# Kernel tuning notes

Measured on AMD Instinct MI355X. Metric: run time of the kernel, lower is better.

## Reference

```python
"""One inference step of a hybrid streaming encoder trunk (DEPTH layers), two request groups sharing all weights.

Layer (pre-RMSNorm, plain residual adds):
  x += 1/2 * SwiGLU_1(RMSNorm(x))
  h  = RMSNorm(x);  z = h @ w_in  (one combined input projection, columns split among head groups)
     head group A (4 heads x 128): HGRN2 gated linear recurrence with state expansion, chunkwise form
     head group B (4 heads x 128): causal chunked spatial gating unit (gMLP), 128-position chunks
  x += concat(o_A, o_B) @ w_out   (one output projection)
  x += 1/2 * SwiGLU_2(RMSNorm(x))
final RMSNorm.

Inputs:
  x_prompt   (BATCH, SEQ, D_MODEL)          first SEQ frames of BATCH new streams, positions 0..SEQ-1
  x_sample   (DEC_BATCH, DEC_SEQ, D_MODEL)   next frames of running streams, positions PAST_LEN..PAST_LEN+DEC_SEQ-1
  state_hgrn (DEPTH, DEC_BATCH, N_HGRN_HEADS, HGRN_HEAD_DIM, HGRN_HEAD_DIM)  carried HGRN2 matrix state
  weights (see setup_inputs)
Outputs (tuple):
  y_prompt            (BATCH, SEQ, D_MODEL)
  y_sample            (DEC_BATCH, DEC_SEQ, D_MODEL)
  state_hgrn_prompt   (DEPTH, BATCH, N_HGRN_HEADS, HGRN_HEAD_DIM, HGRN_HEAD_DIM)     final HGRN2 state of the prompt streams
  state_hgrn_sample   (DEPTH, DEC_BATCH, N_HGRN_HEADS, HGRN_HEAD_DIM, HGRN_HEAD_DIM) updated HGRN2 state of the sample streams
  state_sgu_v_sample  (DEPTH, DEC_BATCH, DEC_SEQ, D_SGU)  normalised v rows of the new (partial) 128-position chunk
"""
import jax, jax.numpy as jnp
from jax import lax

D_MODEL = 1024
BATCH = 32
SEQ = 2048
DEPTH = 4
DEC_BATCH = 32
DEC_SEQ = 64

CHUNK = 64
D_MIX = D_MODEL
D_HGRN = D_MIX // 2
N_HGRN_HEADS = 4
HGRN_HEAD_DIM = D_HGRN // N_HGRN_HEADS
D_SGU = D_MIX - D_HGRN
N_SGU_HEADS = 4
SGU_HEAD_DIM = D_SGU // N_SGU_HEADS
SGU_CHUNK = 128
D_FF = 2816
FFN_RESIDUAL_WEIGHT = 0.5
D_IN = 4 * D_HGRN + 2 * D_SGU
EPS = 1e-6


def rms_norm(x, g):
    x32 = x.astype(jnp.float32)
    y = x32 * lax.rsqrt(jnp.mean(x32 * x32, axis=-1, keepdims=True) + EPS)
    return (y * g.astype(jnp.float32)).astype(x.dtype)


def swiglu(x, w1, w3, w2):
    return (jax.nn.silu(x @ w1) * (x @ w3)) @ w2


def layer_lower_bounds(lb_logits):
    p = jax.nn.softmax(lb_logits.astype(jnp.float32), axis=0)
    return jnp.cumsum(p, axis=0) - p[0:1]


def gla_block_step(S, blk):
    q, k, v, logf = blk
    c = q.shape[2]
    b = jnp.cumsum(logf, axis=2)
    o_inter = jnp.einsum('bhtk,bhkv->bhtv', q * jnp.exp(b), S)
    mask = jnp.tril(jnp.ones((c, c), dtype=bool))[:, :, None]
    diff = b[:, :, :, None, :] - b[:, :, None, :, :]
    decay = jnp.exp(jnp.where(mask, diff, -jnp.inf))
    att = jnp.einsum('bhtk,bhtsk,bhsk->bhts', q, decay, k)
    o = o_inter + jnp.einsum('bhts,bhsv->bhtv', att, v)
    b_last = b[:, :, -1, :]
    S_new = jnp.exp(b_last)[..., None] * S + jnp.einsum(
        'bhsk,bhsv->bhkv', k * jnp.exp(b_last[:, :, None, :] - b), v)
    return S_new, o


def hgrn2_mixer(zq, zf, zi, zg, lb, out_gain, S0):
    B, L, _ = zq.shape
    H, Dh = N_HGRN_HEADS, HGRN_HEAD_DIM
    heads = lambda t: t.astype(jnp.float32).reshape(B, L, H, Dh)
    q = jax.nn.silu(heads(zq)) * (Dh ** -0.5)
    f = lb.reshape(H, Dh) + (1.0 - lb.reshape(H, Dh)) * jax.nn.sigmoid(heads(zf))
    logf = jnp.log(f)
    k = 1.0 - f
    v = heads(zi)
    c = min(L, CHUNK)
    n = L // c
    to_blocks = lambda t: t.reshape(B, n, c, H, Dh).transpose(1, 0, 3, 2, 4)
    S_fin, o = lax.scan(gla_block_step, S0, (to_blocks(q), to_blocks(k), to_blocks(v), to_blocks(logf)))
    o = o.transpose(1, 0, 3, 2, 4).reshape(B, L, H, Dh)
    o = o * lax.rsqrt(jnp.mean(o * o, axis=-1, keepdims=True) + EPS) * out_gain.astype(jnp.float32).reshape(H, Dh)
    o = o * jax.nn.silu(heads(zg))
    return o.reshape(B, L, D_HGRN).astype(zq.dtype), S_fin


def sgu_mixer(zu, zv, ln_g, ln_b, w_s, b_s):
    B, L, _ = zu.shape
    Hs, Ch = N_SGU_HEADS, SGU_HEAD_DIM
    c = min(L, SGU_CHUNK)
    n = L // c
    u = jax.nn.gelu(zu).reshape(B, L, Hs, Ch)
    v = jax.nn.gelu(zv).astype(jnp.float32).reshape(B, L, Hs, Ch)
    mu = jnp.mean(v, axis=-1, keepdims=True)
    var = jnp.mean(jnp.square(v - mu), axis=-1, keepdims=True)
    vn = (v - mu) * lax.rsqrt(var + EPS) * ln_g.astype(jnp.float32).reshape(Hs, Ch) \
        + ln_b.astype(jnp.float32).reshape(Hs, Ch)
    vn = vn.astype(zu.dtype)
    ws = jnp.tril(w_s[:, :c, :c])
    mixed = jnp.einsum('hts,bnshd->bnthd', ws, vn.reshape(B, n, c, Hs, Ch)) \
        + b_s[:, :c].T[None, None, :, :, None]
    out = u * mixed.reshape(B, L, Hs, Ch)
    return out.reshape(B, L, D_SGU), vn.reshape(B, L, D_SGU)


def trunk(x, S0_stack, lbs, norm_ffn1, ffn1_w1, ffn1_w3, ffn1_w2, norm_mix, w_in, hgrn_out_norm,
          sgu_ln_g, sgu_ln_b, sgu_w_s, sgu_b_s, w_out, norm_ffn2, ffn2_w1, ffn2_w3, ffn2_w2, final_norm):
    states, vrows = [], []
    cuts = [D_HGRN, 2 * D_HGRN, 3 * D_HGRN, 4 * D_HGRN, 4 * D_HGRN + D_SGU]
    for l in range(DEPTH):
        x = x + FFN_RESIDUAL_WEIGHT * swiglu(rms_norm(x, norm_ffn1[l]), ffn1_w1[l], ffn1_w3[l], ffn1_w2[l])
        h = rms_norm(x, norm_mix[l])
        zq, zf, zi, zg, zu, zv = jnp.split(h @ w_in[l], cuts, axis=-1)
        o_a, S = hgrn2_mixer(zq, zf, zi, zg, lbs[l], hgrn_out_norm[l], S0_stack[l].astype(jnp.float32))
        o_b, vn = sgu_mixer(zu, zv, sgu_ln_g[l], sgu_ln_b[l], sgu_w_s[l], sgu_b_s[l])
        x = x + jnp.concatenate([o_a, o_b.astype(o_a.dtype)], axis=-1) @ w_out[l]
        x = x + FFN_RESIDUAL_WEIGHT * swiglu(rms_norm(x, norm_ffn2[l]), ffn2_w1[l], ffn2_w3[l], ffn2_w2[l])
        states.append(S)
        vrows.append(vn)
    return rms_norm(x, final_norm), jnp.stack(states), jnp.stack(vrows)


def setup_inputs(seed: int = 0) -> dict:
    key = jax.random.key(seed)
    ks = jax.random.split(key, 24)
    f32 = jnp.float32
    nrm = lambda k, shape, s: jax.random.normal(k, shape, f32) * s
    gain = lambda k, shape: 1.0 + 0.02 * jax.random.normal(k, shape, f32)
    return {
        "x_prompt": nrm(ks[0], (BATCH, SEQ, D_MODEL), 1.0),
        "x_sample": nrm(ks[1], (DEC_BATCH, DEC_SEQ, D_MODEL), 1.0),
        "state_hgrn": nrm(ks[2], (DEPTH, DEC_BATCH, N_HGRN_HEADS, HGRN_HEAD_DIM, HGRN_HEAD_DIM), 0.5),
        "lb_logits": nrm(ks[3], (DEPTH, D_HGRN), 1.0),
        "norm_ffn1": gain(ks[4], (DEPTH, D_MODEL)),
        "ffn1_w1": nrm(ks[5], (DEPTH, D_MODEL, D_FF), D_MODEL ** -0.5),
        "ffn1_w3": nrm(ks[6], (DEPTH, D_MODEL, D_FF), D_MODEL ** -0.5),
        "ffn1_w2": nrm(ks[7], (DEPTH, D_FF, D_MODEL), D_FF ** -0.5),
        "norm_mix": gain(ks[8], (DEPTH, D_MODEL)),
        "w_in": nrm(ks[9], (DEPTH, D_MODEL, D_IN), D_MODEL ** -0.5),
        "hgrn_out_norm": gain(ks[10], (DEPTH, D_HGRN)),
        "sgu_ln_g": gain(ks[11], (DEPTH, D_SGU)),
        "sgu_ln_b": nrm(ks[12], (DEPTH, D_SGU), 0.02),
        "sgu_w_s": nrm(ks[13], (DEPTH, N_SGU_HEADS, SGU_CHUNK, SGU_CHUNK), SGU_CHUNK ** -0.5),
        "sgu_b_s": gain(ks[14], (DEPTH, N_SGU_HEADS, SGU_CHUNK)),
        "w_out": nrm(ks[15], (DEPTH, D_MIX, D_MODEL), D_MIX ** -0.5),
        "norm_ffn2": gain(ks[16], (DEPTH, D_MODEL)),
        "ffn2_w1": nrm(ks[17], (DEPTH, D_MODEL, D_FF), D_MODEL ** -0.5),
        "ffn2_w3": nrm(ks[18], (DEPTH, D_MODEL, D_FF), D_MODEL ** -0.5),
        "ffn2_w2": nrm(ks[19], (DEPTH, D_FF, D_MODEL), D_FF ** -0.5),
        "final_norm": gain(ks[20], (D_MODEL,)),
    }


def reference(x_prompt, x_sample, state_hgrn, lb_logits, norm_ffn1, ffn1_w1, ffn1_w3, ffn1_w2, norm_mix,
              w_in, hgrn_out_norm, sgu_ln_g, sgu_ln_b, sgu_w_s, sgu_b_s, w_out, norm_ffn2, ffn2_w1,
              ffn2_w3, ffn2_w2, final_norm):
    lbs = layer_lower_bounds(lb_logits)
    weights = (norm_ffn1, ffn1_w1, ffn1_w3, ffn1_w2, norm_mix, w_in, hgrn_out_norm, sgu_ln_g, sgu_ln_b,
               sgu_w_s, sgu_b_s, w_out, norm_ffn2, ffn2_w1, ffn2_w3, ffn2_w2, final_norm)
    zeros = jnp.zeros((DEPTH, x_prompt.shape[0], N_HGRN_HEADS, HGRN_HEAD_DIM, HGRN_HEAD_DIM), jnp.float32)
    y_prompt, s_prompt, _ = trunk(x_prompt, zeros, lbs, *weights)
    y_sample, s_sample, v_sample = trunk(x_sample, state_hgrn, lbs, *weights)
    state_hgrn_prompt = s_prompt.astype(x_prompt.dtype)
    state_hgrn_sample = s_sample.astype(state_hgrn.dtype)
    state_sgu_v_sample = v_sample.astype(x_sample.dtype)
    return (y_prompt, y_sample, state_hgrn_prompt, state_hgrn_sample, state_sgu_v_sample)
```

## Files before the change

kernel.hip:

```cpp
#include <hip/hip_runtime.h>
#include <hip/hip_cooperative_groups.h>
#include <cstdio>
#include <cstdint>
namespace cg = cooperative_groups;
namespace pg8 {
#define PG8_LAS __attribute__((address_space(3)))
typedef unsigned short bf16_t;
typedef short bf16x8 __attribute__((ext_vector_type(8)));
typedef float f32x4 __attribute__((ext_vector_type(4)));
typedef unsigned u32x4 __attribute__((ext_vector_type(4)));
constexpr int BM = 256, BK = 64, HALF = 128, HTB = HALF * BK * 2  , STAGE_BYTES = 8 * HTB, NXCD = 8, WGM = 8;

__host__ __device__ __forceinline__ int lds_byte(int r, int c) { const int st = (r >> 4) * 2 + (c >> 5), rr = r & 15, cc = c & 31, ob = rr * 64 + cc * 2; return st * 1024 + (ob ^ (((ob >> 9) & 1) << 5)); }
__host__ __device__ __forceinline__ void stage_rc(int b, int& R, int& C) { const int st = b / 1024, sb = b % 1024, swz = sb ^ (((sb >> 9) & 1) << 5); R = (st >> 1) * 16 + swz / 64; C = (st & 1) * 32 + (swz % 64) / 2; }
__host__ __device__ __forceinline__ int perm32(int rho) { const int n = rho >> 4, i = rho & 15; return 8 * (i >> 2) + 4 * n + (i & 3); }

struct Unit { int pm, pn; };
struct Gemm { const bf16_t* A; const bf16_t* Bt; int M, N, K; };

struct StaticOrder {
    int nM, nN, nwg, G, c;
    __host__ __device__ void init(int M, int N, int G_, int c_) { nM = M / BM; nN = N / BM; nwg = nM * nN; G = G_; c = c_; }
    __host__ __device__ bool next(int i, Unit& u) const {
        const long L = (long)i * G + c; if (L >= nwg) return false;
// ... 80 lines not shown
                        *(f32x4*)(xr + bj * HALF + n * 16) = x;
                        ss += (x[0] * x[0] + x[1] * x[1]) + (x[2] * x[2] + x[3] * x[3]);
                        const f32x4 y = x * gv[bj][n];
                        u32x2 w; w.x = cvt_pk_bf16(y[0], y[1]); w.y = cvt_pk_bf16(y[2], y[3]);
                        *(u32x2*)(gr + bj * HALF + n * 16) = w;
                    }
                ss += __shfl_xor(ss, 16); ss += __shfl_xor(ss, 32);
                if (fq == 0) ssq[(size_t)row * 16 + u.pn * 4 + wc] = ss;
            }
    }
};
template <class Epi, class Sched, bool ALIGN_EPI = false, bool SP2 = false>
__device__ __forceinline__ void gemm_phase(PG8_LAS unsigned char* lds, const Gemm g, const Sched& S, const Epi& E) {
    int tid_ = threadIdx.x; asm volatile("" : "+v"(tid_));
    const int tid = tid_, wid = __builtin_amdgcn_readfirstlane(tid >> 6), lane = tid & 63, wr = wid >> 2, wc = wid & 3, fr = lane & 15, fq = lane >> 4;
    const int K = g.K, nt = K / BK;
    unsigned voffA[2], voffB[2];
#pragma unroll
    for (int i = 0; i < 2; ++i) { int R, C; stage_rc(tid * 16 + i * 8192, R, C); const int Rb = Epi::PERM ? ((R & ~31) + perm32(R & 31)) : R;
        voffA[i] = (unsigned)(R * K + C) * 2u; voffB[i] = (unsigned)(Rb * K + C) * 2u; }
    const size_t kstep = (size_t)(BK * 2);
    const size_t hstep = (size_t)HALF * K * 2;
    const size_t tstep = 2 * hstep;
    const unsigned ldsw = (unsigned)wid * 1024u;
    const int aoff = lds_byte(wr * 64 + fr, fq * 8), boff = lds_byte(wc * 32 + fr, fq * 8);
#define PG8_SA(b, h) (((b) * 2 + (h)) * HTB)
#define PG8_SB(b, h) ((4 + (b) * 2 + (h)) * HTB)
#define PG8_STAGE(bufoff, gbase, voff) do { _Pragma("unroll") for (int _i = 0; _i < 2; ++_i) \
        __builtin_amdgcn_global_load_lds((const unsigned*)((const char*)(gbase) + (voff)[_i]), (PG8_LAS unsigned*)(lds + (bufoff) + ldsw + _i * 8192), 16, 0, 0); } while (0)
#define PG8_LDA(dst, b, h) do { _Pragma("unroll") for (int m = 0; m < 4; ++m) _Pragma("unroll") for (int k = 0; k < 2; ++k) dst[m][k] = *(const PG8_LAS bf16x8*)(lds + PG8_SA(b, h) + aoff + m * 2048 + k * 1024); } while (0)
#define PG8_LDB(dst, b, h) do { _Pragma("unroll") for (int n = 0; n < 2; ++n) _Pragma("unroll") for (int k = 0; k < 2; ++k) dst[n][k] = *(const PG8_LAS bf16x8*)(lds + PG8_SB(b, h) + boff + n * 2048 + k * 1024); } while (0)
#define PG8_MMA(ai, bj, At, Bt) do { __builtin_amdgcn_s_setprio(1); _Pragma("unroll") for (int m = 0; m < 4; ++m) _Pragma("unroll") for (int n = 0; n < 2; ++n) _Pragma("unroll") for (int k = 0; k < 2; ++k) \
        acc[ai][bj][m][n] = __builtin_amdgcn_mfma_f32_16x16x32_bf16(Bt[n][k], At[m][k], acc[ai][bj][m][n], 0, 0, 0); __builtin_amdgcn_s_setprio(0); } while (0)
#define PG8_WAIT_V(n) asm volatile("s_waitcnt vmcnt(" #n ")" ::: "memory")
#define PG8_WAIT_L(n) asm volatile("s_waitcnt lgkmcnt(" #n ")" ::: "memory")
#define PG8_BAR __builtin_amdgcn_s_barrier()
#define PG8_SCHED __builtin_amdgcn_sched_barrier(0)
    Unit cur, nxt; int ui = 0;
    if (!S.next(0, cur)) return;
    f32x4 acc[2][2][4][2];
#pragma unroll
    for (int a = 0; a < 2; ++a)
#pragma unroll
        for (int b = 0; b < 2; ++b)
#pragma unroll
            for (int m = 0; m < 4; ++m)
#pragma unroll
                for (int n = 0; n < 2; ++n) acc[a][b][m][n] = (f32x4){0.f, 0.f, 0.f, 0.f};
    bf16x8 At[4][2], B0[2][2], B1[2][2];
    const char* cA = (const char*)g.A + (size_t)cur.pm * tstep; const char* cB = (const char*)g.Bt + (size_t)cur.pn * tstep;
    S.a_ready(cur);
    if constexpr (SP2) {
        PG8_STAGE(PG8_SB(0, 0), cB, voffB); PG8_STAGE(PG8_SB(0, 1), cB + hstep, voffB); PG8_STAGE(PG8_SA(0, 0), cA, voffA); PG8_STAGE(PG8_SA(0, 1), cA + hstep, voffA);
        if (wr == 1) PG8_BAR;
        PG8_WAIT_V(2); PG8_BAR;
        PG8_STAGE(PG8_SB(1, 0), cB + kstep, voffB); PG8_STAGE(PG8_SA(1, 0), cA + kstep, voffA); PG8_STAGE(PG8_SB(1, 1), cB + hstep + kstep, voffB);
        PG8_WAIT_V(6); PG8_BAR;
    } else {
        PG8_STAGE(PG8_SB(0, 0), cB, voffB); PG8_STAGE(PG8_SA(0, 0), cA, voffA); PG8_STAGE(PG8_SB(0, 1), cB + hstep, voffB); PG8_STAGE(PG8_SA(0, 1), cA + hstep, voffA);
        if (wr == 1) PG8_BAR;
        PG8_WAIT_V(4); PG8_BAR;
        PG8_STAGE(PG8_SB(1, 0), cB + kstep, voffB); PG8_STAGE(PG8_SA(1, 0), cA + kstep, voffA); PG8_STAGE(PG8_SB(1, 1), cB + hstep + kstep, voffB);
        PG8_WAIT_V(6); PG8_BAR;
    }
    for (;;) {
        const bool has_next = S.next(ui + 1, nxt);
        const char* nA = has_next ? (const char*)g.A + (size_t)nxt.pm * tstep : cA; const char* nB = has_next ? (const char*)g.Bt + (size_t)nxt.pn * tstep : cB;
        for (int t = 0; t < nt; t += 2) {
            const bool last = (t == nt - 2);
            const char* a1 = cA + (size_t)(t + 1) * kstep;
            const char* a2 = last ? nA : cA + (size_t)(t + 2) * kstep; const char* b2 = last ? nB : cB + (size_t)(t + 2) * kstep;
            const char* a3 = a2 + kstep; const char* b3 = b2 + kstep;
            if (last && has_next) S.a_ready(nxt);
            if constexpr (SP2) {
            PG8_LDB(B0, 0, 0); PG8_LDB(B1, 0, 1); PG8_SCHED; PG8_LDA(At, 0, 0); PG8_STAGE(PG8_SA(1, 1), a1 + hstep, voffA);
            PG8_WAIT_V(8); PG8_WAIT_L(0); PG8_BAR; PG8_MMA(0, 0, At, B0); PG8_MMA(0, 1, At, B1); PG8_BAR; PG8_SCHED;
            PG8_LDA(At, 0, 1); PG8_STAGE(PG8_SB(0, 0), b2, voffB); PG8_STAGE(PG8_SB(0, 1), b2 + hstep, voffB); PG8_STAGE(PG8_SA(0, 0), a2, voffA);
            PG8_WAIT_V(8); PG8_WAIT_L(0); PG8_BAR; PG8_MMA(1, 0, At, B0); PG8_MMA(1, 1, At, B1); PG8_BAR; PG8_SCHED;
            PG8_LDB(B0, 1, 0); PG8_LDB(B1, 1, 1); PG8_SCHED; PG8_LDA(At, 1, 0); PG8_STAGE(PG8_SA(0, 1), a2 + hstep, voffA);
            PG8_WAIT_V(8); PG8_WAIT_L(0); PG8_BAR; PG8_MMA(0, 0, At, B0); PG8_MMA(0, 1, At, B1); PG8_BAR; PG8_SCHED;
            PG8_LDA(At, 1, 1); PG8_STAGE(PG8_SB(1, 0), b3, voffB); PG8_STAGE(PG8_SB(1, 1), b3 + hstep, voffB); PG8_STAGE(PG8_SA(1, 0), a3, voffA);
            PG8_WAIT_V(8); PG8_WAIT_L(0); PG8_BAR; PG8_MMA(1, 0, At, B0); PG8_MMA(1, 1, At, B1); PG8_BAR; PG8_SCHED;
            } else {
            PG8_LDB(B0, 0, 0); PG8_SCHED; PG8_LDA(At, 0, 0); PG8_STAGE(PG8_SA(1, 1), a1 + hstep, voffA);
            PG8_WAIT_L(8); PG8_BAR; PG8_WAIT_L(0); PG8_MMA(0, 0, At, B0); PG8_BAR; PG8_SCHED;
            PG8_LDB(B1, 0, 1); PG8_STAGE(PG8_SB(0, 0), b2, voffB);
            PG8_BAR; PG8_WAIT_L(0); PG8_MMA(0, 1, At, B1); PG8_BAR;
            PG8_LDA(At, 0, 1); PG8_STAGE(PG8_SA(0, 0), a2, voffA);
            PG8_BAR; PG8_WAIT_L(0); PG8_MMA(1, 0, At, B0); PG8_BAR; PG8_SCHED;
            PG8_STAGE(PG8_SB(0, 1), b2 + hstep, voffB);
            PG8_WAIT_V(6); PG8_BAR; PG8_MMA(1, 1, At, B1); PG8_BAR;
            PG8_LDB(B0, 1, 0); PG8_SCHED; PG8_LDA(At, 1, 0); PG8_STAGE(PG8_SA(0, 1), a2 + hstep, voffA);
            PG8_WAIT_L(8); PG8_BAR; PG8_WAIT_L(0); PG8_MMA(0, 0, At, B0); PG8_BAR; PG8_SCHED;
            PG8_LDB(B1, 1, 1); PG8_STAGE(PG8_SB(1, 0), b3, voffB);
            PG8_BAR; PG8_WAIT_L(0); PG8_MMA(0, 1, At, B1); PG8_BAR;
            PG8_LDA(At, 1, 1); PG8_STAGE(PG8_SA(1, 0), a3, voffA);
            PG8_BAR; PG8_WAIT_L(0); PG8_MMA(1, 0, At, B0); PG8_BAR; PG8_SCHED;
            PG8_STAGE(PG8_SB(1, 1), b3 + hstep, voffB);
            PG8_WAIT_V(6); PG8_BAR; PG8_MMA(1, 1, At, B1); PG8_BAR;
            }
        }
        if constexpr (ALIGN_EPI) { if (wr == 0) PG8_BAR; }
        if constexpr (!Epi::AFTER_DRAIN) { E(acc, cur, wr, wc, fr, fq); S.done(cur); }
        if (!has_next) break;
#pragma unroll
        for (int a = 0; a < 2; ++a)
#pragma unroll
            for (int b = 0; b < 2; ++b)
#pragma unroll
                for (int m = 0; m < 4; ++m)
#pragma unroll
                    for (int n = 0; n < 2; ++n) acc[a][b][m][n] = (f32x4){0.f, 0.f, 0.f, 0.f};
        cur = nxt; cA = nA; cB = nB; ++ui;
        if constexpr (ALIGN_EPI) { if (wr == 1) PG8_BAR; }
    }
    PG8_WAIT_V(0);
    if constexpr (!ALIGN_EPI) { if (wr == 0) PG8_BAR; }
    PG8_BAR;
    if constexpr (Epi::AFTER_DRAIN) { E.fused(acc, cur, wr, wc, fr, fq, lds, wid, lane); S.done(cur); }
#undef PG8_SA
#undef PG8_SB
#undef PG8_STAGE
#undef PG8_LDA
#undef PG8_LDB
#undef PG8_MMA
#undef PG8_WAIT_V
#undef PG8_WAIT_L
#undef PG8_BAR
#undef PG8_SCHED
}
}

#define LAS __attribute__((address_space(3)))
typedef unsigned short bf16;
typedef float f32x4 __attribute__((ext_vector_type(4)));
typedef short bf16x8 __attribute__((ext_vector_type(8)));
typedef unsigned u32x4 __attribute__((ext_vector_type(4)));
typedef unsigned u32x2 __attribute__((ext_vector_type(2)));

constexpr int DM = 1024, DFF = 2816, DIN = 3072, NL = 4;
constexpr int MP = 65536, MSMP = 2048, MROWS = MP + MSMP;
constexpr int NTHREADS = 512, NWAVES = 8;
constexpr int LDS_BYTES = 147456;
constexpr float EPS = 1e-6f;
constexpr size_t SZ_W13 = (size_t)2 * DFF * DM * 2, SZ_W2 = (size_t)DM * DFF * 2, SZ_WIN = (size_t)DIN * DM * 2, SZ_WOUT = (size_t)DM * DM * 2;
constexpr size_t OFF_W13A = 0, OFF_W2A = OFF_W13A + SZ_W13, OFF_WIN = OFF_W2A + SZ_W2, OFF_WOUT = OFF_WIN + SZ_WIN, OFF_W13B = OFF_WOUT + SZ_WOUT, OFF_W2B = OFF_W13B + SZ_W13;
constexpr size_t SZ_WLAYER = OFF_W2B + SZ_W2;
constexpr size_t WS_W = 0;
constexpr size_t WS_XG = ((WS_W + NL * SZ_WLAYER + 4095) / 4096) * 4096;
constexpr size_t WS_Z = WS_XG + (size_t)MROWS * DM * 2;
constexpr size_t WS_O = WS_Z + (size_t)MROWS * DIN * 2;
constexpr size_t WS_SSQ = WS_O + (size_t)MROWS * DM * 2;
constexpr size_t WS_CTR = WS_SSQ + (size_t)13 * MROWS * 16 * 4;
constexpr size_t WS_END = WS_CTR + 4096;
constexpr size_t OUT_STP = (size_t)MROWS * DM, OUT_STS = OUT_STP + (size_t)NL * 32 * 4 * 128 * 128, OUT_VS = OUT_STS + (size_t)NL * 32 * 4 * 128 * 128;

struct Params {
    const float *x_prompt, *x_sample, *state_in, *lb_logits, *norm_ffn1, *f1w1, *f1w3, *f1w2, *norm_mix, *w_in, *hgrn_gain, *sgu_g, *sgu_b, *sgu_w, *sgu_bs, *w_out, *norm_ffn2, *f2w1, *f2w3, *f2w2, *final_norm;
    float* out; unsigned char* ws;
};

__device__ __forceinline__ float bf2f(bf16 v) { return __uint_as_float(((unsigned)v) << 16); }
__device__ __forceinline__ unsigned f2bf(float f) { unsigned u = __float_as_uint(f); return (u + 0x7fffu + ((u >> 16) & 1u)) >> 16; }
__device__ __forceinline__ unsigned pk2(float lo, float hi) { return pg8::cvt_pk_bf16(lo, hi); }
__device__ __forceinline__ float lo_f(unsigned w) { return __uint_as_float(w << 16); }
__device__ __forceinline__ float hi_f(unsigned w) { return __uint_as_float(w & 0xffff0000u); }
__device__ __forceinline__ float silu_f(float x) { return x / (1.0f + __expf(-x)); }
__device__ __forceinline__ float gelu_f(float x) { const float u = 1.5957691216f * (x + 0.044715f * x * x * x); return x / (1.0f + __expf(-u)); }
__device__ __forceinline__ float wave_sum(float v) {
#pragma unroll
    for (int o = 1; o < 64; o <<= 1) v += __shfl_xor(v, o);
    return v;
}
#define LDS_WAIT() asm volatile("s_waitcnt lgkmcnt(0)" ::: "memory")
#define MFMA16(a, b, c) __builtin_amdgcn_mfma_f32_16x16x32_bf16((a), (b), (c), 0, 0, 0)

__device__ __forceinline__ void tr_item(const float* W, int K, int N, bf16* WT, int k0, int n0, int drow0, LAS float* scr, int lane) {
#pragma unroll 8
    for (int i = 0; i < 32; ++i) { const int kk = 2 * i + (lane >> 5); scr[kk * 33 + (lane & 31)] = W[(size_t)(k0 + kk) * N + n0 + (lane & 31)]; }
    LDS_WAIT();
    const int c = lane & 7;
#pragma unroll
    for (int j = 0; j < 4; ++j) { const int n = (lane >> 3) + 8 * j; const LAS float* s = scr + (8 * c) * 33 + n;
        u32x4 o; o.x = pk2(s[0 * 33], s[1 * 33]); o.y = pk2(s[2 * 33], s[3 * 33]); o.z = pk2(s[4 * 33], s[5 * 33]); o.w = pk2(s[6 * 33], s[7 * 33]);
        *(u32x4*)(WT + (size_t)(drow0 + n) * K + k0 + 8 * c) = o; }
    LDS_WAIT();
}
__device__ __forceinline__ void prologue(LAS unsigned char* lds, const Params& p) {
    int tid_ = threadIdx.x; asm volatile("" : "+v"(tid_)); const int tid = tid_, lane = tid & 63, wave = tid >> 6;
    const int gw = blockIdx.x * NWAVES + wave, NGW = gridDim.x * NWAVES;
    LAS float* scr = (LAS float*)(lds + wave * 16384);
    constexpr int I_UP = (DM / 64) * (DFF / 32), I_DN = (DFF / 64) * (DM / 32), I_IN = (DM / 64) * (DIN / 32), I_OUT = (DM / 64) * (DM / 32);
    constexpr int I_LAYER = 6 * I_UP + I_IN + I_OUT;
    static_assert(I_UP == I_DN, "item counts");
    for (int it = gw; it < NL * I_LAYER; it += NGW) {
        const int l = it / I_LAYER; int r = it % I_LAYER;
        bf16* wl = (bf16*)(p.ws + WS_W + (size_t)l * SZ_WLAYER);
        const size_t oup = (size_t)l * DM * DFF, oin = (size_t)l * DM * DIN, oout = (size_t)l * DM * DM;
        if (r < 2 * I_UP) {
            const int w3 = r >= I_UP; r -= w3 * I_UP; const int kb = r / (DFF / 32), nb = r % (DFF / 32), n0 = 32 * nb;
            tr_item((w3 ? p.f1w3 : p.f1w1) + oup, DM, DFF, (bf16*)((unsigned char*)wl + OFF_W13A), 64 * kb, n0, (n0 >> 7) * 256 + (n0 & 127) + w3 * 128 - 0, scr, lane); continue; }
        r -= 2 * I_UP;
        if (r < I_DN) { const int kb = r / (DM / 32), nb = r % (DM / 32); tr_item(p.f1w2 + oup, DFF, DM, (bf16*)((unsigned char*)wl + OFF_W2A), 64 * kb, 32 * nb, 32 * nb, scr, lane); continue; }
        r -= I_DN;
        if (r < I_IN) { const int kb = r / (DIN / 32), nb = r % (DIN / 32); tr_item(p.w_in + oin, DM, DIN, (bf16*)((unsigned char*)wl + OFF_WIN), 64 * kb, 32 * nb, 32 * nb, scr, lane); continue; }
        r -= I_IN;
        if (r < I_OUT) { const int kb = r / (DM / 32), nb = r % (DM / 32); tr_item(p.w_out + oout, DM, DM, (bf16*)((unsigned char*)wl + OFF_WOUT), 64 * kb, 32 * nb, 32 * nb, scr, lane); continue; }
        r -= I_OUT;
        if (r < 2 * I_UP) {
            const int w3 = r >= I_UP; r -= w3 * I_UP; const int kb = r / (DFF / 32), nb = r % (DFF / 32), n0 = 32 * nb;
            tr_item((w3 ? p.f2w3 : p.f2w1) + oup, DM, DFF, (bf16*)((unsigned char*)wl + OFF_W13B), 64 * kb, n0, (n0 >> 7) * 256 + (n0 & 127) + w3 * 128, scr, lane); continue; }
        r -= 2 * I_UP;
        { const int kb = r / (DM / 32), nb = r % (DM / 32); tr_item(p.f2w2 + oup, DFF, DM, (bf16*)((unsigned char*)wl + OFF_W2B), 64 * kb, 32 * nb, 32 * nb, scr, lane); }
    }
    float* X = p.out; bf16* XG = (bf16*)(p.ws + WS_XG); float* ssq = (float*)(p.ws + WS_SSQ);
    for (int m = gw; m < MROWS; m += NGW) {
        const float* src = m < MP ? p.x_prompt + (size_t)m * DM : p.x_sample + (size_t)(m - MP) * DM;
        float ss = 0.f;
#pragma unroll
        for (int j = 0; j < 4; ++j) {
            const f32x4 v = ((const f32x4*)src)[lane + 64 * j]; const f32x4 g = ((const f32x4*)p.norm_ffn1)[lane + 64 * j];
            ss += (v[0] * v[0] + v[1] * v[1]) + (v[2] * v[2] + v[3] * v[3]);
            ((f32x4*)(X + (size_t)m * DM))[lane + 64 * j] = v;
            u32x2 w; w.x = pk2(v[0] * g[0], v[1] * g[1]); w.y = pk2(v[2] * g[2], v[3] * g[3]);
            ((u32x2*)(XG + (size_t)m * DM))[lane + 64 * j] = w;
        }
        ss = wave_sum(ss);
        if (lane < 16) ssq[(size_t)m * 16 + lane] = lane == 0 ? ss : 0.f;
    }
    if (blockIdx.x == 0 && tid < 64) ((unsigned*)(p.ws + WS_CTR))[tid] = 0u;
}

constexpr int H_QA = 0, H_KA = 17408, H_OF = 0, H_KAT = 34816, H_VT = 53248, H_P = 71680, H_ST = 80896, H_SEG = 115712, H_EREF = 117760, H_DEC = 118272, H_SC = 118784;
constexpr int PQ = 136, PT = 72, POF = 132;
__device__ __forceinline__ void hgrn_seq(LAS unsigned char* lds, const Params& p, int l, int b, int h, bool samp) {
    int tid_ = threadIdx.x; asm volatile("" : "+v"(tid_)); const int tid = tid_, lane = tid & 63, w = tid >> 6, fr = lane & 15, fq = lane >> 4;
    const int c = tid & 127, seg = tid >> 7;
    LAS bf16* QA = (LAS bf16*)(lds + H_QA); LAS bf16* KA = (LAS bf16*)(lds + H_KA); LAS bf16* KAT = (LAS bf16*)(lds + H_KAT); LAS bf16* VT = (LAS bf16*)(lds + H_VT);
    LAS bf16* PP = (LAS bf16*)(lds + H_P); LAS bf16* ST = (LAS bf16*)(lds + H_ST); LAS float* OF = (LAS float*)(lds + H_OF);
    LAS float* SEG = (LAS float*)(lds + H_SEG); LAS float* EREF = (LAS float*)(lds + H_EREF); LAS float* DEC = (LAS float*)(lds + H_DEC); LAS float* SC = (LAS float*)(lds + H_SC);
    const bf16* Z = (const bf16*)(p.ws + WS_Z); bf16* O = (bf16*)(p.ws + WS_O);
    float lbv;
    { const float* lg = p.lb_logits + h * 128 + c; const float a0 = lg[0], a1 = lg[512], a2 = lg[1024], a3 = lg[1536];
      const float mx = fmaxf(fmaxf(a0, a1), fmaxf(a2, a3)); const float e0 = __expf(a0 - mx), e1 = __expf(a1 - mx), e2 = __expf(a2 - mx), e3 = __expf(a3 - mx);
      const float cum = (l >= 1 ? e1 : 0.f) + (l >= 2 ? e2 : 0.f) + (l >= 3 ? e3 : 0.f); lbv = cum / (e0 + e1 + e2 + e3); }
    const size_t sbase = (size_t)((l * 32 + b) * 4 + h) * 16384;
    f32x4 S[8];
#pragma unroll
    for (int kt = 0; kt < 8; ++kt)
#pragma unroll
        for (int r = 0; r < 4; ++r) S[kt][r] = samp ? p.state_in[sbase + (size_t)(kt * 16 + 4 * fq + r) * 128 + w * 16 + fr] : 0.f;
    const int nch = samp ? 1 : 32, rbase = samp ? MP + b * 64 : b * 2048;
    const float* gain = p.hgrn_gain + l * 512 + h * 128;
#pragma unroll 1
    for (int n = 0; n < nch; ++n) {
        const int rowc = rbase + n * 64;
        float bl[16], qv[16], kv[16]; unsigned vv[16];
        float run = 0.f;
        { const bf16* zp = Z + (size_t)(rowc + seg * 16) * DIN + h * 128 + c;
#pragma unroll
          for (int i = 0; i < 16; ++i) {
              const float zq = bf2f(zp[(size_t)i * DIN]), zf = bf2f(zp[(size_t)i * DIN + 512]); vv[i] = zp[(size_t)i * DIN + 1024];
              const float sg = 1.0f / (1.0f + __expf(-zf)); const float f = lbv + (1.0f - lbv) * sg;
              run += __logf(f); bl[i] = run; qv[i] = silu_f(zq) * 0.08838834764831845f; kv[i] = 1.0f - f; } }
        SEG[seg * 128 + c] = run;
        __syncthreads();
        { const float s0 = SEG[c], s1 = SEG[128 + c], s2 = SEG[256 + c], s3 = SEG[384 + c];
          const float pre = (seg > 0 ? s0 : 0.f) + (seg > 1 ? s1 : 0.f) + (seg > 2 ? s2 : 0.f), ref = s0 + s1, tot = ref + s2 + s3;
          unsigned kat[8], vtp[8];
#pragma unroll
          for (int i = 0; i < 16; i += 2) {
              const float b0 = pre + bl[i], b1 = pre + bl[i + 1];
              const float qa0 = qv[i] * __expf(fminf(b0 - ref, 80.f)), qa1 = qv[i + 1] * __expf(fminf(b1 - ref, 80.f));
              const float ka0 = kv[i] * __expf(fminf(ref - b0, 80.f)), ka1 = kv[i + 1] * __expf(fminf(ref - b1, 80.f));
              const unsigned kp = pk2(ka0, ka1), qp = pk2(qa0, qa1);
              QA[(seg * 16 + i) * PQ + c] = (bf16)(qp & 0xffffu); QA[(seg * 16 + i + 1) * PQ + c] = (bf16)(qp >> 16);
              KA[(seg * 16 + i) * PQ + c] = (bf16)(kp & 0xffffu); KA[(seg * 16 + i + 1) * PQ + c] = (bf16)(kp >> 16);
              kat[i >> 1] = kp; vtp[i >> 1] = vv[i] | (vv[i + 1] << 16); }
          *(LAS u32x4*)(KAT + c * PT + seg * 16) = (u32x4){kat[0], kat[1], kat[2], kat[3]}; *(LAS u32x4*)(KAT + c * PT + seg * 16 + 8) = (u32x4){kat[4], kat[5], kat[6], kat[7]};
          *(LAS u32x4*)(VT + c * PT + seg * 16) = (u32x4){vtp[0], vtp[1], vtp[2], vtp[3]}; *(LAS u32x4*)(VT + c * PT + seg * 16 + 8) = (u32x4){vtp[4], vtp[5], vtp[6], vtp[7]};
          if (seg == 0) { EREF[c] = __expf(ref); DEC[c] = __expf(tot); SC[c] = __expf(tot - ref); } }
        __syncthreads();
#pragma unroll
        for (int kt = 0; kt < 8; ++kt) { const int k0 = kt * 16 + 4 * fq; const f32x4 er = *(const LAS f32x4*)(EREF + k0);
            u32x2 wv; wv.x = pk2(S[kt][0] * er[0], S[kt][1] * er[1]); wv.y = pk2(S[kt][2] * er[2], S[kt][3] * er[3]);
            *(LAS u32x2*)(ST + (w * 16 + fr) * PQ + k0) = wv; }
        { const int tt = w >> 1;
#pragma unroll
          for (int j = 0; j < 2; ++j) { const int st = (w & 1) * 2 + j; f32x4 a4 = (f32x4){0.f, 0.f, 0.f, 0.f};
              if (st <= tt) {
#pragma unroll
                  for (int ks = 0; ks < 4; ++ks) { const bf16x8 a = *(const LAS bf16x8*)(KA + (st * 16 + fr) * PQ + ks * 32 + fq * 8); const bf16x8 bb = *(const LAS bf16x8*)(QA + (tt * 16 + fr) * PQ + ks * 32 + fq * 8); a4 = MFMA16(a, bb, a4); } }
              const int t = tt * 16 + fr, s0 = st * 16 + 4 * fq;
              u32x2 wv; wv.x = pk2(s0 + 0 <= t ? a4[0] : 0.f, s0 + 1 <= t ? a4[1] : 0.f); wv.y = pk2(s0 + 2 <= t ? a4[2] : 0.f, s0 + 3 <= t ? a4[3] : 0.f);
              *(LAS u32x2*)(PP + t * PT + s0) = wv; } }
        __syncthreads();
        const int tt = w & 3, vt0 = (w >> 2) * 4;
        f32x4 oacc[4];
#pragma unroll
        for (int j = 0; j < 4; ++j) oacc[j] = (f32x4){0.f, 0.f, 0.f, 0.f};
#pragma unroll
        for (int ks = 0; ks < 4; ++ks) { const bf16x8 bb = *(const LAS bf16x8*)(QA + (tt * 16 + fr) * PQ + ks * 32 + fq * 8);
#pragma unroll
            for (int j = 0; j < 4; ++j) { const bf16x8 a = *(const LAS bf16x8*)(ST + ((vt0 + j) * 16 + fr) * PQ + ks * 32 + fq * 8); oacc[j] = MFMA16(a, bb, oacc[j]); } }
#pragma unroll
        for (int ks = 0; ks < 2; ++ks) { const bf16x8 bb = *(const LAS bf16x8*)(PP + (tt * 16 + fr) * PT + ks * 32 + fq * 8);
#pragma unroll
            for (int j = 0; j < 4; ++j) { const bf16x8 a = *(const LAS bf16x8*)(VT + ((vt0 + j) * 16 + fr) * PT + ks * 32 + fq * 8); oacc[j] = MFMA16(a, bb, oacc[j]); } }
        { f32x4 pacc[8];
#pragma unroll
          for (int kt = 0; kt < 8; ++kt) pacc[kt] = (f32x4){0.f, 0.f, 0.f, 0.f};
#pragma unroll
          for (int ks = 0; ks < 2; ++ks) { const bf16x8 bb = *(const LAS bf16x8*)(VT + (w * 16 + fr) * PT + ks * 32 + fq * 8);
#pragma unroll
              for (int kt = 0; kt < 8; ++kt) { const bf16x8 a = *(const LAS bf16x8*)(KAT + (kt * 16 + fr) * PT + ks * 32 + fq * 8); pacc[kt] = MFMA16(a, bb, pacc[kt]); } }
#pragma unroll
          for (int kt = 0; kt < 8; ++kt) { const int k0 = kt * 16 + 4 * fq; const f32x4 de = *(const LAS f32x4*)(DEC + k0), sc = *(const LAS f32x4*)(SC + k0); S[kt] = de * S[kt] + sc * pacc[kt]; } }
        __syncthreads();
#pragma unroll
        for (int j = 0; j < 4; ++j) *(LAS f32x4*)(OF + (tt * 16 + fr) * POF + (vt0 + j) * 16 + 4 * fq) = oacc[j];
        __syncthreads();
        { const int t = tid >> 3, c0 = (tid & 7) * 16;
          f32x4 ov[4]; float ss = 0.f;
#pragma unroll
          for (int q = 0; q < 4; ++q) { ov[q] = *(const LAS f32x4*)(OF + t * POF + c0 + 4 * q); ss += (ov[q][0] * ov[q][0] + ov[q][1] * ov[q][1]) + (ov[q][2] * ov[q][2] + ov[q][3] * ov[q][3]); }
          ss += __shfl_xor(ss, 1); ss += __shfl_xor(ss, 2); ss += __shfl_xor(ss, 4);
          const float rstd = rsqrtf(ss * (1.0f / 128.0f) + EPS);
          const u32x4* zg = (const u32x4*)(Z + (size_t)(rowc + t) * DIN + 1536 + h * 128 + c0);
          u32x4 outw[2];
#pragma unroll
          for (int hh = 0; hh < 2; ++hh) { const u32x4 zw = zg[hh];
#pragma unroll
              for (int e = 0; e < 4; ++e) { const int ci = hh * 8 + e * 2; const f32x4 gq = *(const f32x4*)(gain + c0 + (ci & ~3));
                  const float o0 = ov[ci >> 2][ci & 3] * rstd * gq[ci & 3] * silu_f(lo_f(zw[e])), o1 = ov[(ci + 1) >> 2][(ci + 1) & 3] * rstd * gq[(ci + 1) & 3] * silu_f(hi_f(zw[e]));
                  outw[hh][e] = pk2(o0, o1); } }
          u32x4* op = (u32x4*)(O + (size_t)(rowc + t) * DM + h * 128 + c0); op[0] = outw[0]; op[1] = outw[1]; }
        __syncthreads();
    }
    float* so = p.out + (samp ? OUT_STS : OUT_STP) + sbase;
#pragma unroll
    for (int kt = 0; kt < 8; ++kt)
#pragma unroll
        for (int r = 0; r < 4; ++r) so[(size_t)(kt * 16 + 4 * fq + r) * 128 + w * 16 + fr] = S[kt][r];
}

constexpr int G_WT = 0, G_VNT = 34816, G_BS = 69632;
__device__ __forceinline__ void sgu_unit(LAS unsigned char* lds, const Params& p, int l, int u) {
    int tid_ = threadIdx.x; asm volatile("" : "+v"(tid_)); const int tid = tid_, lane = tid & 63, w = tid >> 6, fr = lane & 15, fq = lane >> 4;
    const bool samp = u >= 2048; const int us = samp ? u - 2048 : u; const int hs = us & 3, ch = us >> 2;
    const int C = samp ? 64 : 128, row0 = samp ? MP + ch * 64 : ch * 128;
    LAS bf16* WT = (LAS bf16*)(lds + G_WT); LAS bf16* VNT = (LAS bf16*)(lds + G_VNT); LAS float* BS = (LAS float*)(lds + G_BS);
    const bf16* Z = (const bf16*)(p.ws + WS_Z); bf16* O = (bf16*)(p.ws + WS_O);
    const int t4 = tid >> 2, q0 = (tid & 3) * 32;
    if (t4 < C) {
        const float* wsrc = p.sgu_w + (size_t)(l * 4 + hs) * 16384 + t4 * 128 + q0;
#pragma unroll
        for (int q = 0; q < 4; ++q) { const f32x4 a = *(const f32x4*)(wsrc + 8 * q), bq = *(const f32x4*)(wsrc + 8 * q + 4); const int s = q0 + 8 * q;
            u32x4 o; o.x = pk2(s + 0 <= t4 ? a[0] : 0.f, s + 1 <= t4 ? a[1] : 0.f); o.y = pk2(s + 2 <= t4 ? a[2] : 0.f, s + 3 <= t4 ? a[3] : 0.f);
            o.z = pk2(s + 4 <= t4 ? bq[0] : 0.f, s + 5 <= t4 ? bq[1] : 0.f); o.w = pk2(s + 6 <= t4 ? bq[2] : 0.f, s + 7 <= t4 ? bq[3] : 0.f);
            *(LAS u32x4*)(WT + t4 * PQ + s) = o; }
        const u32x4* zv = (const u32x4*)(Z + (size_t)(row0 + t4) * DIN + 2560 + hs * 128 + q0);
        float v[32]; float sm = 0.f;
#pragma unroll
        for (int q = 0; q < 4; ++q) { const u32x4 zw = zv[q];
#pragma unroll
            for (int e = 0; e < 4; ++e) { v[q * 8 + e * 2] = gelu_f(lo_f(zw[e])); v[q * 8 + e * 2 + 1] = gelu_f(hi_f(zw[e])); sm += v[q * 8 + e * 2] + v[q * 8 + e * 2 + 1]; } }
        sm += __shfl_xor(sm, 1); sm += __shfl_xor(sm, 2);
        const float mu = sm * (1.0f / 128.0f); float vs = 0.f;
#pragma unroll
        for (int j = 0; j < 32; ++j) { v[j] -= mu; vs += v[j] * v[j]; }
        vs += __shfl_xor(vs, 1); vs += __shfl_xor(vs, 2);
        const float rstd = rsqrtf(vs * (1.0f / 128.0f) + EPS);
        const float* lg = p.sgu_g + l * 512 + hs * 128 + q0; const float* lb = p.sgu_b + l * 512 + hs * 128 + q0;
        float* vo = p.out + OUT_VS + ((size_t)(l * 32 + ch) * 64 + t4) * 512 + hs * 128 + q0;
#pragma unroll
        for (int q = 0; q < 8; ++q) { const f32x4 g4 = *(const f32x4*)(lg + 4 * q), b4 = *(const f32x4*)(lb + 4 * q); f32x4 r;
#pragma unroll
            for (int e = 0; e < 4; ++e) { r[e] = v[4 * q + e] * rstd * g4[e] + b4[e]; VNT[(q0 + 4 * q + e) * PQ + t4] = (bf16)f2bf(r[e]); }
            if (samp) *(f32x4*)(vo + 4 * q) = r; }
    }
    if (tid < 128) BS[tid] = p.sgu_bs[(l * 4 + hs) * 128 + tid];
    __syncthreads();
    if (w * 16 < C) {
        const int nks = (w >> 1) + 1;
        f32x4 acc[8];
#pragma unroll
        for (int dt = 0; dt < 8; ++dt) acc[dt] = (f32x4){0.f, 0.f, 0.f, 0.f};
#pragma unroll 1
        for (int ks = 0; ks < nks; ++ks) { const bf16x8 bb = *(const LAS bf16x8*)(WT + (w * 16 + fr) * PQ + ks * 32 + fq * 8);
#pragma unroll
            for (int dt = 0; dt < 8; ++dt) { const bf16x8 a = *(const LAS bf16x8*)(VNT + (dt * 16 + fr) * PQ + ks * 32 + fq * 8); acc[dt] = MFMA16(a, bb, acc[dt]); } }
        const int t = w * 16 + fr; const float bias = BS[t];
        const bf16* zu = Z + (size_t)(row0 + t) * DIN + 2048 + hs * 128; bf16* op = O + (size_t)(row0 + t) * DM + 512 + hs * 128;
#pragma unroll
        for (int dt = 0; dt < 8; ++dt) { const int d = dt * 16 + 4 * fq; const u32x2 zw = *(const u32x2*)(zu + d);
            u32x2 o; o.x = pk2(gelu_f(lo_f(zw.x)) * (acc[dt][0] + bias), gelu_f(hi_f(zw.x)) * (acc[dt][1] + bias)); o.y = pk2(gelu_f(lo_f(zw.y)) * (acc[dt][2] + bias), gelu_f(hi_f(zw.y)) * (acc[dt][3] + bias));
            *(u32x2*)(op + d) = o; }
    }
    __syncthreads();
}

__device__ __forceinline__ void mixer_phase(LAS unsigned char* lds, const Params& p, int l) {
    for (int q = blockIdx.x; q < 256; q += gridDim.x) { if (q < 128) hgrn_seq(lds, p, l, q >> 2, q & 3, false); else hgrn_seq(lds, p, l, (q - 128) >> 2, (q - 128) & 3, true); }
    LAS int* slot = (LAS int*)(lds + 147456 - 64);
    unsigned* ctr = (unsigned*)(p.ws + WS_CTR) + l;
    for (;;) {
        __syncthreads();
        if (threadIdx.x == 0) *slot = (int)atomicAdd(ctr, 1u);
        __syncthreads();
        const int u = *slot;
        if (u >= 2048 + 128) break;
        sgu_unit(lds, p, l, u);
    }
}

__device__ __forceinline__ void final_norm_phase(const Params& p) {
    int tid_ = threadIdx.x; asm volatile("" : "+v"(tid_)); const int tid = tid_, lane = tid & 63, wave = tid >> 6;
    const int gw = blockIdx.x * NWAVES + wave, NGW = gridDim.x * NWAVES;
    const float* ssq = (const float*)(p.ws + WS_SSQ) + (size_t)12 * MROWS * 16;
    for (int m = gw; m < MROWS; m += NGW) {
        const float rs = pg8::row_rstd(ssq, m);
        f32x4* xr = (f32x4*)(p.out + (size_t)m * DM);
#pragma unroll
        for (int j = 0; j < 4; ++j) { const f32x4 v = xr[lane + 64 * j]; const f32x4 g = ((const f32x4*)p.final_norm)[lane + 64 * j]; xr[lane + 64 * j] = v * rs * g; }
    }
}

__global__ void __launch_bounds__(NTHREADS, 2) fwd_megakernel(Params p) {
    extern __shared__ __attribute__((aligned(16))) unsigned char lds_raw[];
    LAS unsigned char* lds = (LAS unsigned char*)lds_raw;
    cg::grid_group grid = cg::this_grid();
    const int G = gridDim.x, bid = blockIdx.x;
    float* X = p.out; bf16* XG = (bf16*)(p.ws + WS_XG); bf16* ZB = (bf16*)(p.ws + WS_Z); bf16* OB = (bf16*)(p.ws + WS_O); float* ssq = (float*)(p.ws + WS_SSQ);
    prologue(lds, p);
    grid.sync();
#pragma unroll 1
    for (int l = 0; l < NL; ++l) {
        const unsigned char* wl = p.ws + WS_W + (size_t)l * SZ_WLAYER;
        {
            pg8::Gemm g{XG, (const bf16*)(wl + OFF_W13A), MROWS, 2 * DFF, DM}; pg8::StaticOrder S; S.init(MROWS, 2 * DFF, G, bid);
            pg8::EpiSwiglu E{ZB, DFF, ssq + (size_t)(3 * l) * MROWS * 16};
            pg8::gemm_phase<pg8::EpiSwiglu, pg8::StaticOrder, true, true>(lds, g, S, E);
        }
        grid.sync();
        {
            pg8::Gemm g{ZB, (const bf16*)(wl + OFF_W2A), MROWS, DM, DFF}; pg8::StaticOrder S; S.init(MROWS, DM, G, bid);
            pg8::EpiResid E{X, XG, p.norm_mix + l * DM, ssq + (size_t)(3 * l + 1) * MROWS * 16, 0.5f};
            pg8::gemm_phase<pg8::EpiResid, pg8::StaticOrder, true, true>(lds, g, S, E);
        }
        grid.sync();
        {
            pg8::Gemm g{XG, (const bf16*)(wl + OFF_WIN), MROWS, DIN, DM}; pg8::StaticOrder S; S.init(MROWS, DIN, G, bid);
            pg8::EpiScale E{ZB, DIN, ssq + (size_t)(3 * l + 1) * MROWS * 16};
            pg8::gemm_phase<pg8::EpiScale, pg8::StaticOrder, true, true>(lds, g, S, E);
        }
        grid.sync();
        mixer_phase(lds, p, l);
        grid.sync();
        {
            pg8::Gemm g{OB, (const bf16*)(wl + OFF_WOUT), MROWS, DM, DM}; pg8::StaticOrder S; S.init(MROWS, DM, G, bid);
            pg8::EpiResid E{X, XG, p.norm_ffn2 + l * DM, ssq + (size_t)(3 * l + 2) * MROWS * 16, 1.0f};
            pg8::gemm_phase<pg8::EpiResid, pg8::StaticOrder, true, true>(lds, g, S, E);
        }
        grid.sync();
        {
            pg8::Gemm g{XG, (const bf16*)(wl + OFF_W13B), MROWS, 2 * DFF, DM}; pg8::StaticOrder S; S.init(MROWS, 2 * DFF, G, bid);
            pg8::EpiSwiglu E{ZB, DFF, ssq + (size_t)(3 * l + 2) * MROWS * 16};
            pg8::gemm_phase<pg8::EpiSwiglu, pg8::StaticOrder, true, true>(lds, g, S, E);
        }
        grid.sync();
        {
            pg8::Gemm g{ZB, (const bf16*)(wl + OFF_W2B), MROWS, DM, DFF}; pg8::StaticOrder S; S.init(MROWS, DM, G, bid);
            pg8::EpiResid E{X, XG, l < NL - 1 ? p.norm_ffn1 + (l + 1) * DM : p.final_norm, ssq + (size_t)(3 * l + 3) * MROWS * 16, 0.5f};
            pg8::gemm_phase<pg8::EpiResid, pg8::StaticOrder, true, true>(lds, g, S, E);
        }
        grid.sync();
    }
    final_norm_phase(p);
}

extern "C" void kernel_launch(void* const* d_in, const int* in_sizes, int n_in, void* d_out, int out_size, void* d_ws, size_t ws_size, hipStream_t stream) {
    static int grid = 0;
    if (grid == 0) {
        if (n_in != 21 || ws_size < WS_END) { fprintf(stderr, "kernel_launch: unexpected n_in %d or ws_size %zu (need %zu)\n", n_in, ws_size, (size_t)WS_END); grid = -1; return; }
        if (hipFuncSetAttribute((const void*)fwd_megakernel, hipFuncAttributeMaxDynamicSharedMemorySize, LDS_BYTES) != hipSuccess) { fprintf(stderr, "kernel_launch: hipFuncSetAttribute failed\n"); grid = -1; return; }
        int dev = 0, cus = 0, per_cu = 0;
        hipGetDevice(&dev); hipDeviceGetAttribute(&cus, hipDeviceAttributeMultiprocessorCount, dev);
        hipOccupancyMaxActiveBlocksPerMultiprocessor(&per_cu, (const void*)fwd_megakernel, NTHREADS, LDS_BYTES);
        if (per_cu < 1) { fprintf(stderr, "kernel_launch: occupancy query says %d blocks per CU\n", per_cu); per_cu = 1; }
        (void)hipGetLastError();
        grid = cus;
    }
    if (grid < 0) return;
    Params p{};
    p.x_prompt = (const float*)d_in[0]; p.x_sample = (const float*)d_in[1]; p.state_in = (const float*)d_in[2]; p.lb_logits = (const float*)d_in[3]; p.norm_ffn1 = (const float*)d_in[4];
    p.f1w1 = (const float*)d_in[5]; p.f1w3 = (const float*)d_in[6]; p.f1w2 = (const float*)d_in[7]; p.norm_mix = (const float*)d_in[8]; p.w_in = (const float*)d_in[9];
    p.hgrn_gain = (const float*)d_in[10]; p.sgu_g = (const float*)d_in[11]; p.sgu_b = (const float*)d_in[12]; p.sgu_w = (const float*)d_in[13]; p.sgu_bs = (const float*)d_in[14];
    p.w_out = (const float*)d_in[15]; p.norm_ffn2 = (const float*)d_in[16]; p.f2w1 = (const float*)d_in[17]; p.f2w3 = (const float*)d_in[18]; p.f2w2 = (const float*)d_in[19]; p.final_norm = (const float*)d_in[20];
    p.out = (float*)d_out; p.ws = (unsigned char*)d_ws;
    void* args[] = {&p};
    hipError_t e = hipLaunchCooperativeKernel((const void*)fwd_megakernel, dim3(grid), dim3(NTHREADS), args, LDS_BYTES, stream);
    if (e != hipSuccess) fprintf(stderr, "kernel_launch: cooperative launch failed: %s (grid %d)\n", hipGetErrorString(e), grid);
}
```

Measured before the change: 16.16 ms.

## Replace cooperative grid.sync with hierarchical per-XCD atomic barrier

Swaps every grid-wide cooperative sync inside the layer loop for a custom two-level barrier. Blocks first gather per XCD on their own counter, then one leader per XCD meets at a top-level counter, with spin-wait timeouts as a fallback. The aim is to cut cross-die atomic traffic and barrier latency for the many syncs per layer. It also adds a MIX_REPEAT macro for repeating the mixer phase (default 1), extra workspace for barrier words, and a risk around memory-ordering subtleties.

```diff
diff --git a/kernel.hip b/kernel.hip
--- a/kernel.hip
+++ b/kernel.hip
@@ -256,7 +256,8 @@
 constexpr size_t WS_O = WS_Z + (size_t)MROWS * DIN * 2;
 constexpr size_t WS_SSQ = WS_O + (size_t)MROWS * DM * 2;
 constexpr size_t WS_CTR = WS_SSQ + (size_t)13 * MROWS * 16 * 4;
-constexpr size_t WS_END = WS_CTR + 4096;
+constexpr size_t WS_BAR = WS_CTR + 4096;
+constexpr size_t WS_END = WS_BAR + 16384;
 constexpr size_t OUT_STP = (size_t)MROWS * DM, OUT_STS = OUT_STP + (size_t)NL * 32 * 4 * 128 * 128, OUT_VS = OUT_STS + (size_t)NL * 32 * 4 * 128 * 128;
 
 struct Params {
@@ -278,6 +279,74 @@
 }
 #define LDS_WAIT() asm volatile("s_waitcnt lgkmcnt(0)" ::: "memory")
 #define MFMA16(a, b, c) __builtin_amdgcn_mfma_f32_16x16x32_bf16((a), (b), (c), 0, 0, 0)
+
+#define XB_TMO      128
+#define XB_XCNT(j)  (256  + 64 * (j))
+#define XB_XSUB(j)  (1280 + 64 * (j))
+#define XB_XGEN(j)  (2304 + 64 * (j))
+#define XB_TOP      3328
+#define XB_TOPGEN   3392
+#define XCD_BAR_WORDS 3456
+#define XB_SPIN_CAP (1u << 18)
+
+__device__ __forceinline__ unsigned xb_ld(unsigned* p)              { return __hip_atomic_load(p, __ATOMIC_RELAXED, __HIP_MEMORY_SCOPE_AGENT); }
+__device__ __forceinline__ unsigned xb_add(unsigned* p, unsigned v) { return __hip_atomic_fetch_add(p, v, __ATOMIC_RELAXED, __HIP_MEMORY_SCOPE_AGENT); }
+__device__ __forceinline__ unsigned xb_xcc_id() { return (unsigned)__builtin_amdgcn_s_getreg((3 << 11) | 20) & 0xFu; }
+#define XB_SPIN(cond, bar) do { unsigned _sp = 0; while (cond) { __builtin_amdgcn_s_sleep(1); \
+    if ((++_sp & 255u) == 0u) { if (xb_ld(&(bar)[XB_TMO])) break; if (_sp > XB_SPIN_CAP) { atomicAdd(&(bar)[XB_TMO], 1u); break; } } } } while (0)
+
+struct XcdBarrier {
+    unsigned* bar; unsigned x;
+    volatile LAS unsigned* st;
+};
+
+__device__ __forceinline__ XcdBarrier xcd_barrier_post(unsigned* bar, volatile LAS unsigned* st) {
+    XcdBarrier b; b.bar = bar; b.x = xb_xcc_id(); b.st = st;
+    if (threadIdx.x == 0) (void)xb_add(&bar[XB_XCNT(b.x)], 1u);
+    return b;
+}
+__device__ __forceinline__ void xcd_barrier_complete(unsigned* bar, unsigned x, unsigned& nloc, unsigned& nx) {
+    const unsigned G = gridDim.x * gridDim.y * gridDim.z;
+    unsigned sum, cnt, mine, sp = 0u;
+    for (;;) {
+        sum = 0u; cnt = 0u; mine = 0u;
+#pragma unroll
+        for (unsigned j = 0; j < 16; ++j) { const unsigned c = xb_ld(&bar[XB_XCNT(j)]); sum += c; cnt += (c > 0u) ? 1u : 0u; mine = (j == x) ? c : mine; }
+        if (sum == G) break;
+        __builtin_amdgcn_s_sleep(1);
+        if ((++sp & 255u) == 0u) { if (xb_ld(&bar[XB_TMO])) break; if (sp > XB_SPIN_CAP) { atomicAdd(&bar[XB_TMO], 1u); break; } }
+    }
+    nloc = mine > 0u ? mine : 1u; nx = cnt > 0u ? cnt : 1u;
+}
+
+__device__ __forceinline__ void xcd_barrier(const XcdBarrier& b) {
+    asm volatile("s_waitcnt vmcnt(0)" ::: "memory");
+    __syncthreads();
+    if (threadIdx.x == 0) {
+        unsigned* bar = b.bar;
+        __builtin_amdgcn_s_waitcnt(0);
+        unsigned nloc = b.st[0], nx = b.st[1];
+        if (nloc == 0u) { xcd_barrier_complete(bar, b.x, nloc, nx); b.st[0] = nloc; b.st[1] = nx; }
+        const unsigned old = xb_add(&bar[XB_XSUB(b.x)], 1u);
+        const unsigned gen = old / nloc;
+        if (old + 1u == (gen + 1u) * nloc) {
+            __builtin_amdgcn_fence(__ATOMIC_RELEASE, "agent");
+            asm volatile("s_waitcnt vmcnt(0)" ::: "memory");
+            const unsigned og = xb_add(&bar[XB_TOP], 1u);
+            const unsigned tg = og / nx;
+            if (og + 1u == (tg + 1u) * nx) xb_add(&bar[XB_TOPGEN], 1u);
+            else XB_SPIN(xb_ld(&bar[XB_TOPGEN]) == tg, bar);
+            __builtin_amdgcn_fence(__ATOMIC_ACQUIRE, "agent");
+            xb_add(&bar[XB_XGEN(b.x)], 1u);
+            asm volatile("s_waitcnt vmcnt(0)" ::: "memory");
+        } else {
+            XB_SPIN(xb_ld(&bar[XB_XGEN(b.x)]) == gen, bar);
+            __builtin_amdgcn_fence(__ATOMIC_ACQUIRE, "agent");
+            asm volatile("s_waitcnt vmcnt(0)" ::: "memory");
+        }
+    }
+    __syncthreads();
+}
 
 __device__ __forceinline__ void tr_item(const float* W, int K, int N, bf16* WT, int k0, int n0, int drow0, LAS float* scr, int lane) {
 #pragma unroll 8
@@ -332,7 +401,7 @@
         ss = wave_sum(ss);
         if (lane < 16) ssq[(size_t)m * 16 + lane] = lane == 0 ? ss : 0.f;
     }
-    if (blockIdx.x == 0 && tid < 64) ((unsigned*)(p.ws + WS_CTR))[tid] = 0u;
+    if (blockIdx.x == 0) { if (tid < 64) ((unsigned*)(p.ws + WS_CTR))[tid] = 0u; for (int i = tid; i < XCD_BAR_WORDS; i += NTHREADS) ((unsigned*)(p.ws + WS_BAR))[i] = 0u; }
 }
 
 constexpr int H_QA = 0, H_KA = 17408, H_OF = 0, H_KAT = 34816, H_VT = 53248, H_P = 71680, H_ST = 80896, H_SEG = 115712, H_EREF = 117760, H_DEC = 118272, H_SC = 118784;
@@ -504,10 +573,10 @@
     __syncthreads();
 }
 
-__device__ __forceinline__ void mixer_phase(LAS unsigned char* lds, const Params& p, int l) {
+__device__ __forceinline__ void mixer_phase(LAS unsigned char* lds, const Params& p, int l, int rep = 0) {
     for (int q = blockIdx.x; q < 256; q += gridDim.x) { if (q < 128) hgrn_seq(lds, p, l, q >> 2, q & 3, false); else hgrn_seq(lds, p, l, (q - 128) >> 2, (q - 128) & 3, true); }
-    LAS int* slot = (LAS int*)(lds + 147456 - 64);
-    unsigned* ctr = (unsigned*)(p.ws + WS_CTR) + l;
+    LAS int* slot = (LAS int*)(lds + LDS_BYTES - 256);
+    unsigned* ctr = (unsigned*)(p.ws + WS_CTR) + l + 4 * rep;
     for (;;) {
         __syncthreads();
         if (threadIdx.x == 0) *slot = (int)atomicAdd(ctr, 1u);
@@ -536,8 +605,11 @@
     cg::grid_group grid = cg::this_grid();
     const int G = gridDim.x, bid = blockIdx.x;
     float* X = p.out; bf16* XG = (bf16*)(p.ws + WS_XG); bf16* ZB = (bf16*)(p.ws + WS_Z); bf16* OB = (bf16*)(p.ws + WS_O); float* ssq = (float*)(p.ws + WS_SSQ);
+    volatile LAS unsigned* bst = (volatile LAS unsigned*)(lds + LDS_BYTES - 128);
+    if (threadIdx.x == 0) { bst[0] = 0u; bst[1] = 0u; }
     prologue(lds, p);
     grid.sync();
+    const XcdBarrier bar = xcd_barrier_post((unsigned*)(p.ws + WS_BAR), bst);
 #pragma unroll 1
     for (int l = 0; l < NL; ++l) {
         const unsigned char* wl = p.ws + WS_W + (size_t)l * SZ_WLAYER;
@@ -546,39 +618,42 @@
             pg8::EpiSwiglu E{ZB, DFF, ssq + (size_t)(3 * l) * MROWS * 16};
             pg8::gemm_phase<pg8::EpiSwiglu, pg8::StaticOrder, true, true>(lds, g, S, E);
         }
-        grid.sync();
+        xcd_barrier(bar);
         {
             pg8::Gemm g{ZB, (const bf16*)(wl + OFF_W2A), MROWS, DM, DFF}; pg8::StaticOrder S; S.init(MROWS, DM, G, bid);
             pg8::EpiResid E{X, XG, p.norm_mix + l * DM, ssq + (size_t)(3 * l + 1) * MROWS * 16, 0.5f};
             pg8::gemm_phase<pg8::EpiResid, pg8::StaticOrder, true, true>(lds, g, S, E);
         }
-        grid.sync();
+        xcd_barrier(bar);
         {
             pg8::Gemm g{XG, (const bf16*)(wl + OFF_WIN), MROWS, DIN, DM}; pg8::StaticOrder S; S.init(MROWS, DIN, G, bid);
             pg8::EpiScale E{ZB, DIN, ssq + (size_t)(3 * l + 1) * MROWS * 16};
             pg8::gemm_phase<pg8::EpiScale, pg8::StaticOrder, true, true>(lds, g, S, E);
         }
-        grid.sync();
-        mixer_phase(lds, p, l);
-        grid.sync();
+        xcd_barrier(bar);
+#ifndef MIX_REPEAT
+#define MIX_REPEAT 1
+#endif
+#pragma unroll 1
+        for (int rep = 0; rep < MIX_REPEAT; ++rep) { mixer_phase(lds, p, l, rep); xcd_barrier(bar); }
         {
             pg8::Gemm g{OB, (const bf16*)(wl + OFF_WOUT), MROWS, DM, DM}; pg8::StaticOrder S; S.init(MROWS, DM, G, bid);
             pg8::EpiResid E{X, XG, p.norm_ffn2 + l * DM, ssq + (size_t)(3 * l + 2) * MROWS * 16, 1.0f};
             pg8::gemm_phase<pg8::EpiResid, pg8::StaticOrder, true, true>(lds, g, S, E);
         }
-        grid.sync();
+        xcd_barrier(bar);
         {
             pg8::Gemm g{XG, (const bf16*)(wl + OFF_W13B), MROWS, 2 * DFF, DM}; pg8::StaticOrder S; S.init(MROWS, 2 * DFF, G, bid);
             pg8::EpiSwiglu E{ZB, DFF, ssq + (size_t)(3 * l + 2) * MROWS * 16};
             pg8::gemm_phase<pg8::EpiSwiglu, pg8::StaticOrder, true, true>(lds, g, S, E);
         }
-        grid.sync();
+        xcd_barrier(bar);
         {
             pg8::Gemm g{ZB, (const bf16*)(wl + OFF_W2B), MROWS, DM, DFF}; pg8::StaticOrder S; S.init(MROWS, DM, G, bid);
             pg8::EpiResid E{X, XG, l < NL - 1 ? p.norm_ffn1 + (l + 1) * DM : p.final_norm, ssq + (size_t)(3 * l + 3) * MROWS * 16, 0.5f};
             pg8::gemm_phase<pg8::EpiResid, pg8::StaticOrder, true, true>(lds, g, S, E);
         }
-        grid.sync();
+        xcd_barrier(bar);
     }
     final_norm_phase(p);
 }
```

Result: faster. 15.77 ms (-2.4%).
